# Performance work log

Measured on AMD Instinct MI355X. Metric: run time of the kernel, lower is better.

## Reference

```python
import jax, jax.numpy as jnp
from jax import lax
import numpy as np

D_MODEL = 1024
BATCH = 8
SEQ = 2048
DEPTH = 2
DEC_BATCH = 8
DEC_SEQ = 32

CHUNK = 64
MIX_WIDTH = D_MODEL
SGU_WIDTH = MIX_WIDTH // 2
SGU_GROUPS = 4
SGU_GROUP_DIM = SGU_WIDTH // SGU_GROUPS
SGU_CHUNK = 128
DN_WIDTH = MIX_WIDTH - SGU_WIDTH
DN_HEADS = 4
DN_HEAD_DIM = DN_WIDTH // DN_HEADS
CONV_W = 4
CONV_CH = 3 * DN_WIDTH
D_FF = 4 * D_MODEL
IN_WIDTH = 2 * SGU_WIDTH + CONV_CH + DN_WIDTH + 2 * DN_HEADS
EPS = 1e-6


def rmsnorm(x, g):
    xf = x.astype(jnp.float32)
    y = xf * lax.rsqrt(jnp.mean(xf * xf, axis=-1, keepdims=True) + EPS)
    return (y * g.astype(jnp.float32)).astype(x.dtype)


def l2norm(x):
    xf = x.astype(jnp.float32)
    return xf * lax.rsqrt(jnp.sum(xf * xf, axis=-1, keepdims=True) + EPS)


def spatial_gating(u, v, w_s, b_s):
    B, L, _ = u.shape
    P = SGU_CHUNK if L % SGU_CHUNK == 0 else L
    n = L // P
    blk = jnp.arange(P) // CHUNK
    mask = blk[None, :] <= blk[:, None]
    w = jnp.where(mask[None], w_s[:, :P, :P], 0).astype(v.dtype)
    vb = v.reshape(B, n, P, SGU_GROUPS, SGU_GROUP_DIM)
    bias = jnp.swapaxes(b_s[:, :P], 0, 1)[None, None, :, :, None]
    s = jnp.einsum('gpq,bnqgc->bnpgc', w, vb) + bias.astype(v.dtype)
    return u * s.reshape(B, L, SGU_WIDTH)


def causal_conv(x, buf, w):
    L = x.shape[1]
    xp = jnp.concatenate([buf.astype(x.dtype), x], axis=1)
    y = xp[:, 0:L] * w[0]
    for i in range(1, CONV_W):
        y = y + xp[:, i:i + L] * w[i]
    return y, xp[:, -(CONV_W - 1):]


def gated_delta_rule(q, k, v, beta, g, s0):
    B, L, H, Dk = q.shape
    Dv = v.shape[-1]
    C = CHUNK if L % CHUNK == 0 else L
    n = L // C

    def blk(t):
        t = t.reshape((B, n, C, H) + t.shape[3:])
        return jnp.moveaxis(t, 3, 1)

    q, k, v, beta, g = blk(q), blk(k), blk(v), blk(beta), blk(g)
    gc = jnp.cumsum(g, axis=-1)
    diff = gc[..., :, None] - gc[..., None, :]
    idx = jnp.arange(C)
    incl = idx[:, None] >= idx[None, :]
    strict = idx[:, None] > idx[None, :]
    dec_incl = jnp.exp(jnp.where(incl, diff, -jnp.inf))
    dec_strict = jnp.where(strict, dec_incl, 0.0)
    kb = k * beta[..., None]
    a = jnp.einsum('bhnid,bhnjd->bhnij', kb, k) * dec_strict
    lmat = a + jnp.eye(C, dtype=a.dtype)
    rhs = jnp.concatenate([v * beta[..., None], kb * jnp.exp(gc)[..., None]], axis=-1)
    sol = lax.linalg.triangular_solve(lmat, rhs, left_side=True, lower=True, unit_diagonal=True)
    u_c, w_c = sol[..., :Dv], sol[..., Dv:]
    attn = jnp.einsum('bhnid,bhnjd->bhnij', q, k) * dec_incl
    qg = q * jnp.exp(gc)[..., None]
    kg = k * jnp.exp(gc[..., -1:] - gc)[..., None]
    glast = jnp.exp(gc[..., -1])
    xs = (jnp.moveaxis(u_c, 2, 0), jnp.moveaxis(w_c, 2, 0), jnp.moveaxis(attn, 2, 0),
          jnp.moveaxis(qg, 2, 0), jnp.moveaxis(kg, 2, 0), jnp.moveaxis(glast, 2, 0))

    def step(s, inp):
        u_i, w_i, attn_i, qg_i, kg_i, gl_i = inp
        v_new = u_i - jnp.einsum('bhck,bhkv->bhcv', w_i, s)
        o = jnp.einsum('bhck,bhkv->bhcv', qg_i, s) + jnp.einsum('bhij,bhjv->bhiv', attn_i, v_new)
        s = s * gl_i[..., None, None] + jnp.einsum('bhck,bhcv->bhkv', kg_i, v_new)
        return s, o

    s_fin, o = lax.scan(step, s0, xs)
    o = jnp.transpose(o, (1, 0, 3, 2, 4)).reshape(B, L, H, Dv)
    return o, s_fin


def mixer(h, conv_buf, s0, w_in, sgu_norm_g, sgu_w, sgu_b, conv_w, dt_bias, a_log, dn_norm_g, w_out):
    B, L, _ = h.shape
    p = h @ w_in
    o1 = 2 * SGU_WIDTH
    o2 = o1 + CONV_CH
    o3 = o2 + DN_WIDTH
    uv, qkv, z, ab = p[..., :o1], p[..., o1:o2], p[..., o2:o3], p[..., o3:]
    uv = jax.nn.gelu(uv)
    u, v = uv[..., :SGU_WIDTH], uv[..., SGU_WIDTH:]
    v = rmsnorm(v, sgu_norm_g)
    a_out = spatial_gating(u, v, sgu_w, sgu_b)
    qkv, new_buf = causal_conv(qkv, conv_buf, conv_w)
    qkv = jax.nn.silu(qkv).reshape(B, L, 3 * DN_HEADS, DN_HEAD_DIM)
    q = l2norm(qkv[:, :, :DN_HEADS]) * (DN_HEAD_DIM ** -0.5)
    k = l2norm(qkv[:, :, DN_HEADS:2 * DN_HEADS])
    vv = qkv[:, :, 2 * DN_HEADS:].astype(jnp.float32)
    abf = ab.astype(jnp.float32)
    beta = jax.nn.sigmoid(abf[..., :DN_HEADS])
    g = -jnp.exp(a_log.astype(jnp.float32)) * jax.nn.softplus(abf[..., DN_HEADS:] + dt_bias.astype(jnp.float32))
    o, s_new = gated_delta_rule(q, k, vv, beta, g, s0.astype(jnp.float32))
    zf = jax.nn.silu(z.astype(jnp.float32)).reshape(B, L, DN_HEADS, DN_HEAD_DIM)
    b_out = (rmsnorm(o, dn_norm_g) * zf).astype(h.dtype).reshape(B, L, DN_WIDTH)
    out = jnp.concatenate([a_out, b_out], axis=-1) @ w_out
    return out, new_buf, s_new, v


def trunk(x, c, conv_state, delta_state, ada_w, ada_b, norm_mix_g, norm_ffn_g, w_in, sgu_norm_g,
          sgu_w, sgu_b, conv_w, dt_bias, a_log, dn_norm_g, w_out, w_up, w_down, final_norm_g):
    convs, deltas, vrows = [], [], []
    cs = jax.nn.silu(c)
    for l in range(DEPTH):
        mod = (cs @ ada_w[l] + ada_b[l])[:, None, :]
        sh1, sc1, gt1, sh2, sc2, gt2 = jnp.split(mod, 6, axis=-1)
        h = rmsnorm(x, norm_mix_g[l]) * (1 + sc1) + sh1
        m, nb, ns, vr = mixer(h, conv_state[l], delta_state[l], w_in[l], sgu_norm_g[l], sgu_w[l], sgu_b[l],
                              conv_w[l], dt_bias[l], a_log[l], dn_norm_g[l], w_out[l])
        x = x + gt1 * m
        h = rmsnorm(x, norm_ffn_g[l]) * (1 + sc2) + sh2
        x = x + gt2 * (jnp.square(jax.nn.relu(h @ w_up[l])) @ w_down[l])
        convs.append(nb)
        deltas.append(ns.astype(x.dtype))
        vrows.append(vr)
    y = rmsnorm(x, final_norm_g)
    return y, jnp.stack(convs), jnp.stack(deltas), jnp.stack(vrows)


def setup_inputs(seed: int = 0) -> dict:
    key = jax.random.key(seed)
    ks = jax.random.split(key, 24)
    f32 = jnp.float32
    nrm = lambda k, s, sc: jax.random.normal(k, s, f32) * sc
    dt = jnp.exp(jax.random.uniform(ks[15], (DEPTH, DN_HEADS), f32, np.log(1e-3), np.log(1e-1)))
    return {
        "x_prompt": nrm(ks[0], (BATCH, SEQ, D_MODEL), 1.0),
        "x_sample": nrm(ks[1], (DEC_BATCH, DEC_SEQ, D_MODEL), 1.0),
        "c_prompt": nrm(ks[2], (BATCH, D_MODEL), 1.0),
        "c_sample": nrm(ks[3], (DEC_BATCH, D_MODEL), 1.0),
        "state_conv": nrm(ks[4], (DEPTH, DEC_BATCH, CONV_W - 1, CONV_CH), 1.0),
        "state_delta": nrm(ks[5], (DEPTH, DEC_BATCH, DN_HEADS, DN_HEAD_DIM, DN_HEAD_DIM), 0.1),
        "ada_w": nrm(ks[6], (DEPTH, D_MODEL, 6 * D_MODEL), D_MODEL ** -0.5),
        "ada_b": nrm(ks[7], (DEPTH, 6 * D_MODEL), 0.02),
        "norm_mix_g": 1.0 + nrm(ks[8], (DEPTH, D_MODEL), 0.02),
        "norm_ffn_g": 1.0 + nrm(ks[9], (DEPTH, D_MODEL), 0.02),
        "w_in": nrm(ks[10], (DEPTH, D_MODEL, IN_WIDTH), D_MODEL ** -0.5),
        "sgu_norm_g": 1.0 + nrm(ks[11], (DEPTH, SGU_WIDTH), 0.02),
        "sgu_w": nrm(ks[12], (DEPTH, SGU_GROUPS, SGU_CHUNK, SGU_CHUNK), SGU_CHUNK ** -0.5),
        "sgu_b": nrm(ks[13], (DEPTH, SGU_GROUPS, SGU_CHUNK), 0.02),
        "conv_w": nrm(ks[14], (DEPTH, CONV_W, CONV_CH), CONV_W ** -0.5),
        "dt_bias": dt + jnp.log(-jnp.expm1(-dt)),
        "a_log": jnp.log(jax.random.uniform(ks[16], (DEPTH, DN_HEADS), f32, 1.0, 16.0)),
        "dn_norm_g": 1.0 + nrm(ks[17], (DEPTH, DN_HEAD_DIM), 0.02),
        "w_out": nrm(ks[18], (DEPTH, MIX_WIDTH, D_MODEL), MIX_WIDTH ** -0.5),
        "w_up": nrm(ks[19], (DEPTH, D_MODEL, D_FF), D_MODEL ** -0.5),
        "w_down": nrm(ks[20], (DEPTH, D_FF, D_MODEL), D_FF ** -0.5),
        "final_norm_g": 1.0 + nrm(ks[21], (D_MODEL,), 0.02),
    }


def reference(x_prompt, x_sample, c_prompt, c_sample, state_conv, state_delta, ada_w, ada_b, norm_mix_g,
              norm_ffn_g, w_in, sgu_norm_g, sgu_w, sgu_b, conv_w, dt_bias, a_log, dn_norm_g, w_out, w_up,
              w_down, final_norm_g):
    conv0 = jnp.zeros((DEPTH, x_prompt.shape[0], CONV_W - 1, CONV_CH), x_prompt.dtype)
    delta0 = jnp.zeros((DEPTH, x_prompt.shape[0], DN_HEADS, DN_HEAD_DIM, DN_HEAD_DIM), jnp.float32)
    y_prompt, prompt_conv, prompt_delta, _ = trunk(
        x_prompt, c_prompt, conv0, delta0, ada_w, ada_b, norm_mix_g, norm_ffn_g, w_in, sgu_norm_g,
        sgu_w, sgu_b, conv_w, dt_bias, a_log, dn_norm_g, w_out, w_up, w_down, final_norm_g)
    y_sample, sample_conv, sample_delta, sample_sgu_v = trunk(
        x_sample, c_sample, state_conv, state_delta, ada_w, ada_b, norm_mix_g, norm_ffn_g, w_in, sgu_norm_g,
        sgu_w, sgu_b, conv_w, dt_bias, a_log, dn_norm_g, w_out, w_up, w_down, final_norm_g)
    return (y_prompt, y_sample, prompt_conv, prompt_delta, sample_conv, sample_delta, sample_sgu_v)
```

## Files before the change

kernel.hip:

```cpp
#include <hip/hip_runtime.h>
#include <hip/hip_cooperative_groups.h>
#include <cstdio>
#include <cstdint>
namespace cg = cooperative_groups;
namespace pg8 {
#define PG8_LAS __attribute__((address_space(3)))
typedef unsigned short bf16_t;
typedef short bf16x8 __attribute__((ext_vector_type(8)));
typedef float f32x4 __attribute__((ext_vector_type(4)));
typedef unsigned u32x4 __attribute__((ext_vector_type(4)));
constexpr int BM = 256, BK = 64, HALF = 128, HTB = HALF * BK * 2  , STAGE_BYTES = 8 * HTB, NXCD = 8, WGM = 8;

__host__ __device__ __forceinline__ int lds_byte(int r, int c) { const int st = (r >> 4) * 2 + (c >> 5), rr = r & 15, cc = c & 31, ob = rr * 64 + cc * 2; return st * 1024 + (ob ^ (((ob >> 9) & 1) << 5)); }
__host__ __device__ __forceinline__ void stage_rc(int b, int& R, int& C) { const int st = b / 1024, sb = b % 1024, swz = sb ^ (((sb >> 9) & 1) << 5); R = (st >> 1) * 16 + swz / 64; C = (st & 1) * 32 + (swz % 64) / 2; }
__host__ __device__ __forceinline__ int perm32(int rho) { const int n = rho >> 4, i = rho & 15; return 8 * (i >> 2) + 4 * n + (i & 3); }

struct Unit { int pm, pn; };
struct Gemm { const bf16_t* A; const bf16_t* Bt; int M, N, K; };

struct StaticOrder {
    int nM, nN, nwg, G, c;
    __host__ __device__ void init(int M, int N, int G_, int c_) { nM = M / BM; nN = N / BM; nwg = nM * nN; G = G_; c = c_; }
    __host__ __device__ bool next(int i, Unit& u) const {
        const long L = (long)i * G + c; if (L >= nwg) return false;
// ... 147 lines not shown
constexpr size_t WS_MOD = WS_ATT + (size_t)NSLOT * 4096 * 2;
constexpr size_t WS_BG = WS_MOD + 2 * 16 * 6144 * 4;
constexpr size_t WS_GL = WS_BG + (size_t)TT * 8 * 4;
constexpr size_t WS_BAR = (WS_GL + NSLOT * 4 + 511) / 256 * 256;
constexpr size_t WS_END = WS_BAR + 3456 * 4 + 256;
static_assert(WS_A + (size_t)TT * 4096 * 2 <= WS_B, "hidden overlay");
static_assert(WS_B + (size_t)TT * 1024 * 2 <= WS_ATT, "hbuf overlay");
static_assert(WS_END <= 256 * MiB, "ws");
constexpr size_t O_YS = (size_t)TP * 1024, O_PCONV = O_YS + (size_t)TS * 1024, O_PDELTA = O_PCONV + 2 * 8 * 3 * 1536,
                 O_SCONV = O_PDELTA + 2 * 8 * 4 * 128 * 128, O_SDELTA = O_SCONV + 2 * 8 * 3 * 1536, O_SGUV = O_SDELTA + 2 * 8 * 4 * 128 * 128,
                 O_END = O_SGUV + 2 * 8 * 32 * 512;
constexpr int LDS_BYTES = 156 * 1024;

struct Params { const float* in[22]; float* out; unsigned char* ws; int ph_lo, ph_hi; };

typedef __bf16 hwbf2 __attribute__((ext_vector_type(2)));
typedef float f32x2_t __attribute__((ext_vector_type(2)));
__device__ __forceinline__ unsigned pk2(float lo, float hi) { const f32x2_t v = {lo, hi}; return __builtin_bit_cast(unsigned, __builtin_convertvector(v, hwbf2)); }
__device__ __forceinline__ unsigned short f2bf(float f) { return (unsigned short)(pk2(f, 0.f) & 0xffffu); }
__device__ __forceinline__ float bf2f(unsigned short b) { return __uint_as_float(((unsigned)b) << 16); }
__device__ __forceinline__ float bflo(unsigned w) { return __uint_as_float(w << 16); }
__device__ __forceinline__ float bfhi(unsigned w) { return __uint_as_float(w & 0xffff0000u); }
__device__ __forceinline__ float wave_sum(float v) {
#pragma unroll
    for (int o = 32; o >= 1; o >>= 1) v += __shfl_xor(v, o);
    return v; }
__device__ __forceinline__ float silu_f(float x) { return x * __builtin_amdgcn_rcpf(1.f + __expf(-x)); }
__device__ __forceinline__ float sigmoid_f(float x) { return __builtin_amdgcn_rcpf(1.f + __expf(-x)); }
__device__ __forceinline__ float gelu_tanh(float x) { return x * __builtin_amdgcn_rcpf(1.f + __expf(-1.5957691216f * (x + 0.044715f * x * x * x))); }
__device__ __forceinline__ int row_tb(int r) { return r < TP ? (r >> 11) : 8 + ((r - TP) >> 5); }
__device__ __forceinline__ bf16x8 mk8(unsigned a, unsigned b, unsigned c, unsigned d) { u32x4 v = {a, b, c, d}; return __builtin_bit_cast(bf16x8, v); }
__device__ __forceinline__ int tid_l() { int t = threadIdx.x; asm volatile("" : "+v"(t)); return t; }
__device__ __forceinline__ int bid_l() { int t = blockIdx.x; asm volatile("" : "+s"(t)); return t; }
#define MFMA16(a, b, c) __builtin_amdgcn_mfma_f32_16x16x32_bf16((a), (b), (c), 0, 0, 0)

struct EpiP {
    static constexpr bool PERM = true, AFTER_DRAIN = false;
    bf16_t* O;
    __device__ __forceinline__ void operator()(const f32x4 (&acc)[2][2][4][2], const pg8::Unit& u, int wr, int wc, int fr, int fq) const {
        const int row0 = u.pm * 256 + wr * 64 + fr, col0 = u.pn * 256 + wc * 32 + 8 * fq; const bool act = u.pn < 4, zact = u.pn >= 10;
#pragma unroll
        for (int ai = 0; ai < 2; ++ai)
#pragma unroll
            for (int m = 0; m < 4; ++m) { bf16_t* rowp = O + (size_t)(row0 + ai * 128 + m * 16) * 3072 + col0;
#pragma unroll
                for (int bj = 0; bj < 2; ++bj) { f32x4 v0 = acc[ai][bj][m][0], v1 = acc[ai][bj][m][1];
                    if (act) {
#pragma unroll
                        for (int j = 0; j < 4; ++j) { v0[j] = gelu_tanh(v0[j]); v1[j] = gelu_tanh(v1[j]); } }
                    if (zact) {
#pragma unroll
                        for (int j = 0; j < 4; ++j) { v0[j] = silu_f(v0[j]); v1[j] = silu_f(v1[j]); } }
                    u32x4 w; w.x = pg8::cvt_pk_bf16(v0[0], v0[1]); w.y = pg8::cvt_pk_bf16(v0[2], v0[3]); w.z = pg8::cvt_pk_bf16(v1[0], v1[1]); w.w = pg8::cvt_pk_bf16(v1[2], v1[3]);
                    *(u32x4*)(rowp + bj * 128) = w; } }
    }
    __device__ __forceinline__ void row8(int r, int c, const float (&v)[8]) const {
        float t[8];
#pragma unroll
        for (int j = 0; j < 8; ++j) t[j] = c < 1024 ? gelu_tanh(v[j]) : (c >= 2560 ? silu_f(v[j]) : v[j]);
        u32x4 w; w.x = pk2(t[0], t[1]); w.y = pk2(t[2], t[3]); w.z = pk2(t[4], t[5]); w.w = pk2(t[6], t[7]);
        *(u32x4*)(O + (size_t)r * 3072 + c) = w; }
};
struct EpiH {
    static constexpr bool PERM = true, AFTER_DRAIN = false;
    bf16_t* O;
    __device__ __forceinline__ void operator()(const f32x4 (&acc)[2][2][4][2], const pg8::Unit& u, int wr, int wc, int fr, int fq) const {
        const int row0 = u.pm * 256 + wr * 64 + fr, col0 = u.pn * 256 + wc * 32 + 8 * fq;
#pragma unroll
        for (int ai = 0; ai < 2; ++ai)
#pragma unroll
            for (int m = 0; m < 4; ++m) { bf16_t* rowp = O + (size_t)(row0 + ai * 128 + m * 16) * 4096 + col0;
#pragma unroll
                for (int bj = 0; bj < 2; ++bj) { f32x4 v0 = acc[ai][bj][m][0], v1 = acc[ai][bj][m][1];
#pragma unroll
                    for (int j = 0; j < 4; ++j) { const float a = fmaxf(v0[j], 0.f), b = fmaxf(v1[j], 0.f); v0[j] = a * a; v1[j] = b * b; }
                    u32x4 w; w.x = pg8::cvt_pk_bf16(v0[0], v0[1]); w.y = pg8::cvt_pk_bf16(v0[2], v0[3]); w.z = pg8::cvt_pk_bf16(v1[0], v1[1]); w.w = pg8::cvt_pk_bf16(v1[2], v1[3]);
                    *(u32x4*)(rowp + bj * 128) = w; } }
    }
    __device__ __forceinline__ void row8(int r, int c, const float (&v)[8]) const {
        float t[8];
#pragma unroll
        for (int j = 0; j < 8; ++j) { const float a = fmaxf(v[j], 0.f); t[j] = a * a; }
        u32x4 w; w.x = pk2(t[0], t[1]); w.y = pk2(t[2], t[3]); w.z = pk2(t[4], t[5]); w.w = pk2(t[6], t[7]);
        *(u32x4*)(O + (size_t)r * 4096 + c) = w; }
};
struct EpiRes {
    static constexpr bool PERM = false, AFTER_DRAIN = false;
    const float* base_p; const float* base_s; float* out; const float* gate;
    __device__ __forceinline__ void operator()(const f32x4 (&acc)[2][2][4][2], const pg8::Unit& u, int wr, int wc, int fr, int fq) const {
        const int row0 = u.pm * 256 + wr * 64 + fr, col0 = u.pn * 256 + wc * 32 + 4 * fq;
#pragma unroll
        for (int ai = 0; ai < 2; ++ai)
#pragma unroll
            for (int m = 0; m < 4; ++m) { const int r = row0 + ai * 128 + m * 16; const int tb = row_tb(r);
                const float* bp = (r < TP) ? base_p + (size_t)r * 1024 : base_s + (size_t)(r - TP) * 1024; float* op = out + (size_t)r * 1024; const float* gp = gate + tb * 6144;
#pragma unroll
                for (int bj = 0; bj < 2; ++bj)
#pragma unroll
                    for (int n = 0; n < 2; ++n) { const int c = col0 + bj * 128 + n * 16; const f32x4 bv = *(const f32x4*)(bp + c), gv = *(const f32x4*)(gp + c);
                        *(f32x4*)(op + c) = bv + gv * acc[ai][bj][m][n]; } }
    }
    __device__ __forceinline__ void row8(int r, int c, const float (&v)[8]) const {
        const float* bp = base_s + (size_t)(r - TP) * 1024 + c; const float* gp = gate + row_tb(r) * 6144 + c; float* op = out + (size_t)r * 1024 + c;
        const f32x4 b0 = *(const f32x4*)bp, b1 = *(const f32x4*)(bp + 4), g0 = *(const f32x4*)gp, g1 = *(const f32x4*)(gp + 4);
        *(f32x4*)op = b0 + g0 * (f32x4){v[0], v[1], v[2], v[3]}; *(f32x4*)(op + 4) = b1 + g1 * (f32x4){v[4], v[5], v[6], v[7]}; }
};
template <bool ALIGN, class Epi> __device__ __forceinline__ void run_gemm(LAS unsigned char* lds, const bf16_t* A, const bf16_t* Bt, int N, int K, const Epi& E) {
    pg8::Gemm g; g.A = A; g.Bt = Bt; g.M = TP; g.N = N; g.K = K;
    pg8::StaticOrder S; S.init(TP, N, (int)gridDim.x, bid_l());
    pg8::gemm_phase<Epi, pg8::StaticOrder, ALIGN, true>(lds, g, S, E);
}
template <int TM, int TN, int UNR, class Epi> __device__ __forceinline__ void small_gemm(LAS unsigned char* lds, const bf16_t* A, const bf16_t* Bt, int N, int K, const Epi& E) {
    constexpr int MT = TM / 16, NT = TN / 16;
    const int tid = tid_l(), lane = tid & 63, wave = tid >> 6, x = lane & 15, kq = lane >> 4;
    const int ntn = N / TN, ntiles = (TS / TM) * ntn, kw = K / 8;
    LAS float* red = (LAS float*)lds;
    for (int t = bid_l(); t < ntiles; t += gridDim.x) {
        const int tm = t / ntn, tn = t - tm * ntn;
        const bf16_t* ap = A + (size_t)(TP + tm * TM + x) * K + wave * kw + kq * 8;
        const bf16_t* bp = Bt + (size_t)(tn * TN + x) * K + wave * kw + kq * 8;
        f32x4 acc[NT][MT];
#pragma unroll
        for (int nt = 0; nt < NT; ++nt)
#pragma unroll
            for (int mt = 0; mt < MT; ++mt) acc[nt][mt] = (f32x4){0.f, 0.f, 0.f, 0.f};
        for (int ks0 = 0; ks0 < kw / 32; ks0 += UNR) {
            bf16x8 af[UNR][MT], bfr[UNR][NT];
#pragma unroll
            for (int j = 0; j < UNR; ++j) {
#pragma unroll
                for (int mt = 0; mt < MT; ++mt) af[j][mt] = *(const bf16x8*)(ap + (size_t)mt * 16 * K + (ks0 + j) * 32);
#pragma unroll
                for (int nt = 0; nt < NT; ++nt) bfr[j][nt] = *(const bf16x8*)(bp + (size_t)nt * 16 * K + (ks0 + j) * 32); }
            __builtin_amdgcn_sched_barrier(0);
#pragma unroll
            for (int j = 0; j < UNR; ++j)
#pragma unroll
                for (int nt = 0; nt < NT; ++nt)
// ... 58 lines not shown
                for (int w = 0; w < 8; ++w) s += red[(w * 16 + tb) * 64 + ln];
                mod[(size_t)(l * 16 + tb) * 6144 + cgp * 64 + ln] = s; }
            __syncthreads();
        }
    }
    __syncthreads();
    LAS float* tile = (LAS float*)lds;
    for (int it = bid; it < 1536; it += G) {
        const int l = it / 768; int r = it % 768; const float* W; int ldw, K, kt, nt; bf16_t* Bt;
        if (r < 192) { W = P.in[10] + (size_t)l * 1024 * 3080; ldw = 3080; K = 1024; Bt = (bf16_t*)(P.ws + l * W_LAYER + W_IN); kt = r / 12; nt = r % 12; }
        else if (r < 256) { r -= 192; W = P.in[18] + (size_t)l * 1024 * 1024; ldw = 1024; K = 1024; Bt = (bf16_t*)(P.ws + l * W_LAYER + W_OUT); kt = r / 4; nt = r % 4; }
        else if (r < 512) { r -= 256; W = P.in[19] + (size_t)l * 1024 * 4096; ldw = 4096; K = 1024; Bt = (bf16_t*)(P.ws + l * W_LAYER + W_UP); kt = r / 16; nt = r % 16; }
        else { r -= 512; W = P.in[20] + (size_t)l * 4096 * 1024; ldw = 1024; K = 4096; Bt = (bf16_t*)(P.ws + l * W_LAYER + W_DOWN); kt = r / 4; nt = r % 4; }
        transpose_tile4(W, ldw, Bt, K, kt * 64, nt * 256, tile);
    }
}

template <bool MIX> __device__ __forceinline__ void phase_h(const Params& P, int l, LAS unsigned char* lds) {
    const int tid = tid_l(), lane = tid & 63, wave = tid >> 6;
    const float* gamma = (MIX ? P.in[8] : P.in[9]) + l * 1024;
    const float* mod = (const float*)(P.ws + WS_MOD) + (size_t)l * 16 * 6144;
    const int shoff = MIX ? 0 : 3072, scoff = MIX ? 1024 : 4096;
    bf16_t* hbuf = (bf16_t*)(P.ws + WS_B);
    float* bg = (float*)(P.ws + WS_BG);
    const float* wab = P.in[10] + (size_t)l * 1024 * 3080 + 3072;
    LAS float* wT = (LAS float*)lds;
    if (MIX) {
#pragma unroll
        for (int i = 0; i < 2; ++i) { const int j = tid + 512 * i; const f32x4 w0 = *(const f32x4*)(wab + (size_t)j * 3080), w1 = *(const f32x4*)(wab + (size_t)j * 3080 + 4);
            wT[j] = w0[0]; wT[1024 + j] = w0[1]; wT[2048 + j] = w0[2]; wT[3072 + j] = w0[3]; wT[4096 + j] = w1[0]; wT[5120 + j] = w1[1]; wT[6144 + j] = w1[2]; wT[7168 + j] = w1[3]; }
        __syncthreads();
    }
    const int gw = bid_l() * 8 + wave;
#define XROW(r_) ((MIX && l == 0) ? ((r_) < TP ? P.in[0] + (size_t)(r_) * 1024 : P.in[1] + (size_t)((r_) - TP) * 1024) : P.out + (size_t)(r_) * 1024)
#define LOAD_MOD(tb_) do { const float* mp_ = mod + (tb_) * 6144; _Pragma("unroll") for (int i_ = 0; i_ < 4; ++i_) { const int j_ = lane * 4 + 256 * i_; \
        const f32x4 g4_ = *(const f32x4*)(gamma + j_), sc4_ = *(const f32x4*)(mp_ + scoff + j_); csv[i_] = g4_ * (sc4_ + 1.f); shv[i_] = *(const f32x4*)(mp_ + shoff + j_); } } while (0)
    if (gw * 8 >= TP) return;
    f32x4 csv[4], shv[4], v[4];
    { const float* xr = XROW(gw * 8);
#pragma unroll
      for (int i = 0; i < 4; ++i) v[i] = *(const f32x4*)(xr + lane * 4 + 256 * i); }
    LOAD_MOD((gw * 8) >> 11);
    const int nrows = gw < TS ? 9 : 8;
    for (int it = 0; it < nrows; ++it) {
        const int r = it < 8 ? gw * 8 + it : TP + gw;
        f32x4 vnx[4];
        if (it + 1 < nrows) { const float* xn = XROW(it + 1 < 8 ? gw * 8 + it + 1 : TP + gw);
#pragma unroll
            for (int i = 0; i < 4; ++i) vnx[i] = *(const f32x4*)(xn + lane * 4 + 256 * i); }
        if (it == 8) LOAD_MOD(8 + (gw >> 5));
        float ss = 0.f;
#pragma unroll
        for (int i = 0; i < 4; ++i) ss += v[i][0] * v[i][0] + v[i][1] * v[i][1] + v[i][2] * v[i][2] + v[i][3] * v[i][3];
        ss = wave_sum(ss);
        const float rstd = rsqrtf(ss * (1.f / 1024.f) + 1e-6f);
        float ab[8];
#pragma unroll
        for (int e = 0; e < 8; ++e) ab[e] = 0.f;
#pragma unroll
        for (int i = 0; i < 4; ++i) { const int j = lane * 4 + 256 * i;
            const f32x4 hv = v[i] * rstd * csv[i] + shv[i];
            u32x2 w; w.x = pk2(hv[0], hv[1]); w.y = pk2(hv[2], hv[3]);
            *(u32x2*)(hbuf + (size_t)r * 1024 + j) = w;
            if (MIX) {
#pragma unroll
                for (int c = 0; c < 8; ++c) { const f32x4 w4 = *(const LAS f32x4*)(wT + c * 1024 + j); ab[c] += hv[0] * w4[0] + hv[1] * w4[1] + hv[2] * w4[2] + hv[3] * w4[3]; } }
        }
        if (MIX) {
            const bool h1 = lane & 32, h2 = lane & 16, h3 = lane & 8;
            float k4[4], k2[2];
#pragma unroll
            for (int i = 0; i < 4; ++i) { const float send = h1 ? ab[i] : ab[4 + i]; k4[i] = (h1 ? ab[4 + i] : ab[i]) + __shfl_xor(send, 32); }
#pragma unroll
            for (int i = 0; i < 2; ++i) { const float send = h2 ? k4[i] : k4[2 + i]; k2[i] = (h2 ? k4[2 + i] : k4[i]) + __shfl_xor(send, 16); }
            float k1 = (h3 ? k2[1] : k2[0]) + __shfl_xor(h3 ? k2[0] : k2[1], 8);
            k1 += __shfl_xor(k1, 4); k1 += __shfl_xor(k1, 2); k1 += __shfl_xor(k1, 1);
            if ((lane & 7) == 0) { const int idx = lane >> 3, h = idx & 3;
                if (idx < 4) bg[(size_t)r * 8 + h] = sigmoid_f(k1);
                else { const float xx = k1 + P.in[15][l * 4 + h]; const float sp = xx > 20.f ? xx : log1pf(expf(xx)); bg[(size_t)r * 8 + 4 + h] = -expf(P.in[16][l * 4 + h]) * sp; } }
        }
#pragma unroll
        for (int i = 0; i < 4; ++i) v[i] = vnx[i];
    }
#undef XROW
#undef LOAD_MOD
}

template <int C> struct B1Raw { static constexpr int NCH = (C + 3) * 48, NB = (NCH + 511) / 512; };
template <int C> __device__ __forceinline__ void b1_issue(const Params& P, int l, int it, int tid, u32x4 (&rv)[B1Raw<C>::NB]) {
    const bool sample = it >= 1024; const int bh = sample ? it - 1024 : it >> 5, ci = sample ? 0 : it & 31, b = bh >> 2, h = bh & 3;
    const int row0 = sample ? TP + b * 32 : b * 2048 + ci * 64; const bool first = ci == 0;
    const bf16_t* p = (const bf16_t*)(P.ws + WS_A);
#pragma unroll
    for (int i = 0; i < B1Raw<C>::NB; ++i) { const int idx = tid + 512 * i; rv[i] = (u32x4){0u, 0u, 0u, 0u};
        if (idx < B1Raw<C>::NCH) { const int rr = idx / 48, cc = idx - rr * 48, tt = rr - 3, ch = (cc >> 4) * 512 + h * 128 + (cc & 15) * 8;
            if (tt >= 0 || !first) rv[i] = *(const u32x4*)(p + (size_t)(row0 + tt) * 3072 + 1024 + ch);
            else if (sample) { const float* sp = P.in[4] + ((size_t)(l * 8 + b) * 3 + rr) * 1536 + ch; const f32x4 a = *(const f32x4*)sp, c4 = *(const f32x4*)(sp + 4);
                rv[i] = (u32x4){pk2(a[0], a[1]), pk2(a[2], a[3]), pk2(c4[0], c4[1]), pk2(c4[2], c4[3])}; } } }
}
template <int C> __device__ __forceinline__ void b1_item(const Params& P, int l, int it, int nxt, u32x4 (&rv)[B1Raw<C>::NB], LAS unsigned char* lds) {
    constexpr int NT = C / 16;
    const int tid = tid_l(), lane = tid & 63, wave = tid >> 6;
    const bool sample = it >= 1024; const int slot = it, bh = sample ? it - 1024 : it >> 5, ci = sample ? 0 : it & 31, b = bh >> 2, h = bh & 3;
    const int row0 = sample ? TP + b * 32 : b * 2048 + ci * 64; const bool last = sample || ci == 31;
    LAS float* F0 = (LAS float*)lds;
    LAS float* F1 = (LAS float*)(lds + 33792);
    LAS float* F2 = (LAS float*)(lds + 67584);
    LAS bf16_t* QB = (LAS bf16_t*)(lds + 101376);
    LAS bf16_t* KB = (LAS bf16_t*)(lds + 118784);
    LAS bf16_t* KBB = (LAS bf16_t*)(lds + 136192);
    LAS float* rn = (LAS float*)(lds + 153600);
    LAS float* betas = rn + 128;
    LAS float* gcs = betas + 64;
    LAS float* egs = gcs + 64;
    LAS float* egls = egs + 64;
    const float* bg = (const float*)(P.ws + WS_BG);
    bf16_t* UC = (bf16_t*)(P.ws + WS_UC) + (size_t)slot * 8192; bf16_t* WC = (bf16_t*)(P.ws + WS_WC) + (size_t)slot * 8192;
// ... 309 lines not shown
        if (PC == 128) { pt = wave; ct0 = 0; nks = (pt < 4) ? 2 : 4; } else { pt = wave & 1; ct0 = (wave >> 1) * 2; nks = 1; }
        const int prow = 16 * pt + m; const float* wrow = P.in[12] + ((size_t)(l * 4 + g) * 128 + prow) * 128;
        bf16x8 Wf[KS];
#pragma unroll
        for (int s = 0; s < KS; ++s) { if (s < nks) { const f32x4 a = *(const f32x4*)(wrow + 32 * s + kq * 8), c = *(const f32x4*)(wrow + 32 * s + kq * 8 + 4);
                Wf[s] = mk8(pk2(a[0], a[1]), pk2(a[2], a[3]), pk2(c[0], c[1]), pk2(c[2], c[3])); } else Wf[s] = mk8(0u, 0u, 0u, 0u); }
        const float bias = P.in[13][(l * 4 + g) * 128 + prow];
        const size_t row = (size_t)(row0 + prow);
        constexpr int NCT = PC == 128 ? 8 : 2;
        u32x2 urv[NCT];
#pragma unroll
        for (int i = 0; i < NCT; ++i) urv[i] = *(const u32x2*)(p + row * 3072 + g * 128 + 16 * (ct0 + i) + kq * 4);
#pragma unroll
        for (int i = 0; i < NCT; ++i) { const int ct = ct0 + i; f32x4 acc = {0.f, 0.f, 0.f, 0.f};
#pragma unroll
            for (int s = 0; s < KS; ++s) if (s < nks) acc = MFMA16(*(const LAS bf16x8*)(vT + (16 * ct + m) * LDV + ((32 * s + kq * 8) ^ SGU_SWZ(16 * ct + m))), Wf[s], acc);
            const int ch = g * 128 + 16 * ct + kq * 4;
            const u32x2 ur = urv[i];
            u32x2 w; w.x = pk2(bflo(ur.x) * (acc[0] + bias), bfhi(ur.x) * (acc[1] + bias)); w.y = pk2(bflo(ur.y) * (acc[2] + bias), bfhi(ur.y) * (acc[3] + bias));
            *(u32x2*)(mixcat + row * 1024 + ch) = w; }
        __syncthreads();
    }
}
__device__ __forceinline__ void phase_scan_sgu(const Params& P, int l, LAS unsigned char* lds) {
    const int bid = bid_l(); const bool isScan = bid < 128; const int j = bid - 128;
    if (isScan) scan_job<64>(P, l, (bid & 7) + 8 * (bid >> 5), (bid >> 3) & 3, false, lds);
    else scan_job<32>(P, l, (j & 7) + 8 * (j >> 5), (j >> 3) & 3, true, lds);
    const int nq = isScan ? 1 : 3;
    for (int k = 0; k < nq; ++k) { const int qi = isScan ? 384 + bid : j + 128 * k; const int it = qi >> 2, g = qi & 3, b = it >> 4, n = it & 15;
        sgu_item<128>(P, l, b, b * 2048 + n * 128, false, g, g + 1, lds); }
    if (!isScan && j < 8) sgu_item<32>(P, l, j, TP + j * 32, true, 0, 4, lds);
}

__device__ __forceinline__ void phase_final(const Params& P) {
    const int tid = tid_l(), lane = tid & 63, wave = tid >> 6;
    for (int r = bid_l() * 8 + wave; r < TT; r += gridDim.x * 8) { float* xr = P.out + (size_t)r * 1024;
        f32x4 v[4]; float ss = 0.f;
#pragma unroll
        for (int i = 0; i < 4; ++i) { v[i] = *(const f32x4*)(xr + lane * 4 + 256 * i); ss += v[i][0] * v[i][0] + v[i][1] * v[i][1] + v[i][2] * v[i][2] + v[i][3] * v[i][3]; }
        ss = wave_sum(ss); const float rstd = rsqrtf(ss * (1.f / 1024.f) + 1e-6f);
#pragma unroll
        for (int i = 0; i < 4; ++i) { const f32x4 g4 = *(const f32x4*)(P.in[21] + lane * 4 + 256 * i); *(f32x4*)(xr + lane * 4 + 256 * i) = v[i] * rstd * g4; } }
}

#define XB_TMO      128
#define XB_XCNT(j)  (256  + 64 * (j))
#define XB_XSUB(j)  (1280 + 64 * (j))
#define XB_XGEN(j)  (2304 + 64 * (j))
#define XB_TOP      3328
#define XB_TOPGEN   3392
#define XCD_BAR_WORDS 3456
#define XB_SPIN_CAP (1u << 18)

__device__ __forceinline__ unsigned xb_ld(unsigned* p)              { return __hip_atomic_load(p, __ATOMIC_RELAXED, __HIP_MEMORY_SCOPE_AGENT); }
__device__ __forceinline__ unsigned xb_add(unsigned* p, unsigned v) { return __hip_atomic_fetch_add(p, v, __ATOMIC_RELAXED, __HIP_MEMORY_SCOPE_AGENT); }
__device__ __forceinline__ unsigned xb_xcc_id() { return (unsigned)__builtin_amdgcn_s_getreg((3 << 11) | 20) & 0xFu; }
#define XB_SPIN(cond, bar) do { unsigned _sp = 0; while (cond) { __builtin_amdgcn_s_sleep(1); \
    if ((++_sp & 255u) == 0u) { if (xb_ld(&(bar)[XB_TMO])) break; if (_sp > XB_SPIN_CAP) { atomicAdd(&(bar)[XB_TMO], 1u); break; } } } } while (0)

struct XcdBarrier {
    unsigned* bar; unsigned x;
    volatile LAS unsigned* st;
};

__device__ __forceinline__ XcdBarrier xcd_barrier_post(unsigned* bar, volatile LAS unsigned* st) {
    XcdBarrier b; b.bar = bar; b.x = xb_xcc_id(); b.st = st;
    if (threadIdx.x == 0) (void)xb_add(&bar[XB_XCNT(b.x)], 1u);
    return b;
}
__device__ __forceinline__ void xcd_barrier_complete(unsigned* bar, unsigned x, unsigned& nloc, unsigned& nx) {
    const unsigned G = gridDim.x * gridDim.y * gridDim.z;
    unsigned sum, cnt, mine, sp = 0u;
    for (;;) {
        sum = 0u; cnt = 0u; mine = 0u;
#pragma unroll
        for (unsigned j = 0; j < 16; ++j) { const unsigned c = xb_ld(&bar[XB_XCNT(j)]); sum += c; cnt += (c > 0u) ? 1u : 0u; mine = (j == x) ? c : mine; }
        if (sum == G) break;
        __builtin_amdgcn_s_sleep(1);
        if ((++sp & 255u) == 0u) { if (xb_ld(&bar[XB_TMO])) break; if (sp > XB_SPIN_CAP) { atomicAdd(&bar[XB_TMO], 1u); break; } }
    }
    nloc = mine > 0u ? mine : 1u; nx = cnt > 0u ? cnt : 1u;
}

__device__ __forceinline__ void xcd_barrier(const XcdBarrier& b) {
    asm volatile("s_waitcnt vmcnt(0)" ::: "memory");
    __syncthreads();
    if (threadIdx.x == 0) {
        unsigned* bar = b.bar;
        __builtin_amdgcn_s_waitcnt(0);
        unsigned nloc = b.st[0], nx = b.st[1];
        if (nloc == 0u) { xcd_barrier_complete(bar, b.x, nloc, nx); b.st[0] = nloc; b.st[1] = nx; }
        const unsigned old = xb_add(&bar[XB_XSUB(b.x)], 1u);
        const unsigned gen = old / nloc;
        if (old + 1u == (gen + 1u) * nloc) {
            __builtin_amdgcn_fence(__ATOMIC_RELEASE, "agent");
            asm volatile("s_waitcnt vmcnt(0)" ::: "memory");
            const unsigned og = xb_add(&bar[XB_TOP], 1u);
            const unsigned tg = og / nx;
            if (og + 1u == (tg + 1u) * nx) xb_add(&bar[XB_TOPGEN], 1u);
            else XB_SPIN(xb_ld(&bar[XB_TOPGEN]) == tg, bar);
            __builtin_amdgcn_fence(__ATOMIC_ACQUIRE, "agent");
            xb_add(&bar[XB_XGEN(b.x)], 1u);
            asm volatile("s_waitcnt vmcnt(0)" ::: "memory");
        } else {
            XB_SPIN(xb_ld(&bar[XB_TOPGEN]) == gen, bar);
            __builtin_amdgcn_fence(__ATOMIC_ACQUIRE, "agent");
            asm volatile("s_waitcnt vmcnt(0)" ::: "memory");
        }
    }
    __syncthreads();
}

constexpr int N_PHASES = 20;
__global__ void __launch_bounds__(512, 2) mega(Params P) {
    extern __shared__ __attribute__((aligned(16))) unsigned char lds_raw[];
    LAS unsigned char* lds = (LAS unsigned char*)lds_raw;
    cg::grid_group grid = cg::this_grid();
    unsigned* barw = (unsigned*)(P.ws + WS_BAR);
    volatile LAS unsigned* bst = (volatile LAS unsigned*)(lds + 155648);
    if (threadIdx.x < 2) bst[threadIdx.x] = 0u;
    __syncthreads();
    XcdBarrier bar = xcd_barrier_post(barw, bst);
    if (P.ph_hi > 1000) grid.sync();
    int ph = 0;
#ifndef PROBE_KIND
#define PROBE_KIND -1
#endif
#define PHASE(kind, ...) do { if (ph >= P.ph_lo && ph < P.ph_hi) { int nrep_ = ((kind) == PROBE_KIND) ? 2 : 1; asm volatile("" : "+s"(nrep_)); \
        for (int rep_ = 0; rep_ < nrep_; ++rep_) { __VA_ARGS__; if (rep_ + 1 < nrep_) __syncthreads(); } \
        if (ph + 1 < P.ph_hi) xcd_barrier(bar); } ++ph; } while (0)
    PHASE(0, phase0(P, lds));
#pragma unroll 1
    for (int l = 0; l < 2; ++l) {
        const unsigned char* wl = P.ws + (size_t)l * W_LAYER;
        const float* modl = (const float*)(P.ws + WS_MOD) + (size_t)l * 16 * 6144;
        PHASE(1, phase_h<true>(P, l, lds));
        PHASE(2, { EpiP e; e.O = (bf16_t*)(P.ws + WS_A); run_gemm<true>(lds, (const bf16_t*)(P.ws + WS_B), (const bf16_t*)(wl + W_IN), 3072, 1024, e);
                small_gemm<64, 64, 4>(lds, (const bf16_t*)(P.ws + WS_B), (const bf16_t*)(wl + W_IN), 3072, 1024, e); });
        PHASE(3, phase_b1(P, l, lds));
        PHASE(4, phase_scan_sgu(P, l, lds));
        PHASE(10, phase_gnorm(P, l));
        PHASE(5, { EpiRes e; e.base_p = l == 0 ? P.in[0] : P.out; e.base_s = l == 0 ? P.in[1] : P.out + O_YS; e.out = P.out; e.gate = modl + 2048;
                run_gemm<false>(lds, (const bf16_t*)(P.ws + WS_ACT), (const bf16_t*)(wl + W_OUT), 1024, 1024, e);
                small_gemm<32, 32, 4>(lds, (const bf16_t*)(P.ws + WS_ACT), (const bf16_t*)(wl + W_OUT), 1024, 1024, e); });
        PHASE(6, phase_h<false>(P, l, lds));
        PHASE(7, { EpiH e; e.O = (bf16_t*)(P.ws + WS_A); run_gemm<true>(lds, (const bf16_t*)(P.ws + WS_B), (const bf16_t*)(wl + W_UP), 4096, 1024, e);
                small_gemm<64, 64, 4>(lds, (const bf16_t*)(P.ws + WS_B), (const bf16_t*)(wl + W_UP), 4096, 1024, e); });
        PHASE(8, { EpiRes e; e.base_p = P.out; e.base_s = P.out + O_YS; e.out = P.out; e.gate = modl + 5120;
                run_gemm<false>(lds, (const bf16_t*)(P.ws + WS_A), (const bf16_t*)(wl + W_DOWN), 1024, 4096, e);
                small_gemm<32, 32, 8>(lds, (const bf16_t*)(P.ws + WS_A), (const bf16_t*)(wl + W_DOWN), 1024, 4096, e); });
    }
    PHASE(9, phase_final(P));
#undef PHASE
}

#ifndef MK_PER_PHASE
#define MK_PER_PHASE 0
#endif
extern "C" void kernel_launch(void* const* d_in, const int* in_sizes, int n_in, void* d_out, int out_size, void* d_ws, size_t ws_size, hipStream_t stream) {
    static int grid = 0;
    if (grid == 0) {
        if (n_in != 22 || (size_t)out_size != O_END || ws_size < WS_END) { fprintf(stderr, "kernel_launch: unexpected shapes: n_in %d out %d ws %zu (need %zu)\n", n_in, out_size, ws_size, (size_t)WS_END); grid = -1; return; }
        int dev = 0, cus = 0, per_cu = 0;
        if (hipGetDevice(&dev) != hipSuccess || hipDeviceGetAttribute(&cus, hipDeviceAttributeMultiprocessorCount, dev) != hipSuccess) { grid = -1; return; }
        if (hipFuncSetAttribute((const void*)mega, hipFuncAttributeMaxDynamicSharedMemorySize, LDS_BYTES) != hipSuccess) { fprintf(stderr, "kernel_launch: hipFuncSetAttribute failed\n"); grid = -1; return; }
        if (hipOccupancyMaxActiveBlocksPerMultiprocessor(&per_cu, (const void*)mega, 512, LDS_BYTES) != hipSuccess || per_cu < 1) { fprintf(stderr, "kernel_launch: occupancy query says %d\n", per_cu); (void)hipGetLastError(); grid = -1; return; }
        if (cus < 256) { fprintf(stderr, "kernel_launch: needs 256 CUs, device has %d\n", cus); grid = -1; return; }
        grid = 256;
    }
    if (grid < 0) return;
    Params p{};
    for (int i = 0; i < 22; ++i) p.in[i] = (const float*)d_in[i];
    p.out = (float*)d_out; p.ws = (unsigned char*)d_ws;
#if MK_PER_PHASE
    for (int ph = 0; ph < N_PHASES; ++ph) { p.ph_lo = ph; p.ph_hi = ph + 1; hipLaunchKernelGGL(mega, dim3(grid), dim3(512), LDS_BYTES, stream, p); }
#else
    p.ph_lo = 0; p.ph_hi = N_PHASES;
    if (hipMemsetAsync((char*)d_ws + WS_BAR, 0, 3456 * 4, stream) != hipSuccess) { fprintf(stderr, "kernel_launch: memset of the barrier words failed\n"); return; }
    void* args[] = {&p};
    const hipError_t e = hipLaunchCooperativeKernel((const void*)mega, dim3(grid), dim3(512), args, LDS_BYTES, stream);
    if (e != hipSuccess) fprintf(stderr, "kernel_launch: cooperative launch failed: %s (grid %d)\n", hipGetErrorString(e), grid);
#endif
}
```

Baseline: 1.443 ms.

## Keep residual stream in bf16 stored inside output buffer's upper half

The residual stream x between layers is now stored as bf16 in the back half of the output buffer instead of fp32, so residual GEMM epilogues and the norm phases move half the bytes. The residual epilogue switches to the permuted 8-wide store layout. The final RMSNorm reads the bf16 rows, preloads the rows that overlap the aliased region, and uses a grid barrier before writing the fp32 result over them. Rounding the residual to bf16 after every sublayer adds precision loss, and a barrier-handling line is also changed.

Result: faster. 1.406 ms (-2.6%).

```diff
diff --git a/kernel.hip b/kernel.hip
--- a/kernel.hip
+++ b/kernel.hip
@@ -203,6 +203,8 @@
 __device__ __forceinline__ bf16x8 mk8(unsigned a, unsigned b, unsigned c, unsigned d) { u32x4 v = {a, b, c, d}; return __builtin_bit_cast(bf16x8, v); }
 __device__ __forceinline__ int tid_l() { int t = threadIdx.x; asm volatile("" : "+v"(t)); return t; }
 __device__ __forceinline__ int bid_l() { int t = blockIdx.x; asm volatile("" : "+s"(t)); return t; }
+__device__ __forceinline__ bf16_t* xb_ptr(const Params& P) { return (bf16_t*)((unsigned char*)P.out + (size_t)TT * 2048); }
+__device__ __forceinline__ f32x4 bf4(u32x2 t) { return (f32x4){bflo(t.x), bfhi(t.x), bflo(t.y), bfhi(t.y)}; }
 #define MFMA16(a, b, c) __builtin_amdgcn_mfma_f32_16x16x32_bf16((a), (b), (c), 0, 0, 0)
 
 struct EpiP {
@@ -256,25 +258,29 @@
         *(u32x4*)(O + (size_t)r * 4096 + c) = w; }
 };
 struct EpiRes {
-    static constexpr bool PERM = false, AFTER_DRAIN = false;
-    const float* base_p; const float* base_s; float* out; const float* gate;
+    static constexpr bool PERM = true, AFTER_DRAIN = false;
+    const float* base_p; const float* base_s; bf16_t* xb; const float* gate; int basef32;
     __device__ __forceinline__ void operator()(const f32x4 (&acc)[2][2][4][2], const pg8::Unit& u, int wr, int wc, int fr, int fq) const {
-        const int row0 = u.pm * 256 + wr * 64 + fr, col0 = u.pn * 256 + wc * 32 + 4 * fq;
+        const int row0 = u.pm * 256 + wr * 64 + fr, col0 = u.pn * 256 + wc * 32 + 8 * fq;
 #pragma unroll
         for (int ai = 0; ai < 2; ++ai)
 #pragma unroll
-            for (int m = 0; m < 4; ++m) { const int r = row0 + ai * 128 + m * 16; const int tb = row_tb(r);
-                const float* bp = (r < TP) ? base_p + (size_t)r * 1024 : base_s + (size_t)(r - TP) * 1024; float* op = out + (size_t)r * 1024; const float* gp = gate + tb * 6144;
-#pragma unroll
-                for (int bj = 0; bj < 2; ++bj)
-#pragma unroll
-                    for (int n = 0; n < 2; ++n) { const int c = col0 + bj * 128 + n * 16; const f32x4 bv = *(const f32x4*)(bp + c), gv = *(const f32x4*)(gp + c);
-                        *(f32x4*)(op + c) = bv + gv * acc[ai][bj][m][n]; } }
+            for (int m = 0; m < 4; ++m) { const int r = row0 + ai * 128 + m * 16; const float* gp = gate + row_tb(r) * 6144; bf16_t* xr = xb + (size_t)r * 1024;
+#pragma unroll
+                for (int bj = 0; bj < 2; ++bj) { const int c = col0 + bj * 128; const f32x4 g0 = *(const f32x4*)(gp + c), g1 = *(const f32x4*)(gp + c + 4); f32x4 b0, b1;
+                    if (basef32) { const float* bp = (r < TP) ? base_p + (size_t)r * 1024 : base_s + (size_t)(r - TP) * 1024; b0 = *(const f32x4*)(bp + c); b1 = *(const f32x4*)(bp + c + 4); }
+                    else { const u32x4 raw = *(const u32x4*)(xr + c); b0 = bf4((u32x2){raw.x, raw.y}); b1 = bf4((u32x2){raw.z, raw.w}); }
+                    const f32x4 x0 = b0 + g0 * acc[ai][bj][m][0], x1 = b1 + g1 * acc[ai][bj][m][1];
+                    *(u32x4*)(xr + c) = (u32x4){pk2(x0[0], x0[1]), pk2(x0[2], x0[3]), pk2(x1[0], x1[1]), pk2(x1[2], x1[3])}; }
+                if (m & 1) asm volatile("" ::: "memory"); }
     }
     __device__ __forceinline__ void row8(int r, int c, const float (&v)[8]) const {
-        const float* bp = base_s + (size_t)(r - TP) * 1024 + c; const float* gp = gate + row_tb(r) * 6144 + c; float* op = out + (size_t)r * 1024 + c;
-        const f32x4 b0 = *(const f32x4*)bp, b1 = *(const f32x4*)(bp + 4), g0 = *(const f32x4*)gp, g1 = *(const f32x4*)(gp + 4);
-        *(f32x4*)op = b0 + g0 * (f32x4){v[0], v[1], v[2], v[3]}; *(f32x4*)(op + 4) = b1 + g1 * (f32x4){v[4], v[5], v[6], v[7]}; }
+        const float* gp = gate + row_tb(r) * 6144 + c; bf16_t* xr = xb + (size_t)r * 1024 + c;
+        const f32x4 g0 = *(const f32x4*)gp, g1 = *(const f32x4*)(gp + 4); f32x4 b0, b1;
+        if (basef32) { const float* bp = base_s + (size_t)(r - TP) * 1024 + c; b0 = *(const f32x4*)bp; b1 = *(const f32x4*)(bp + 4); }
+        else { const u32x4 raw = *(const u32x4*)xr; b0 = bf4((u32x2){raw.x, raw.y}); b1 = bf4((u32x2){raw.z, raw.w}); }
+        const f32x4 x0 = b0 + g0 * (f32x4){v[0], v[1], v[2], v[3]}, x1 = b1 + g1 * (f32x4){v[4], v[5], v[6], v[7]};
+        *(u32x4*)xr = (u32x4){pk2(x0[0], x0[1]), pk2(x0[2], x0[3]), pk2(x1[0], x1[1]), pk2(x1[2], x1[3])}; }
 };
 template <bool ALIGN, class Epi> __device__ __forceinline__ void run_gemm(LAS unsigned char* lds, const bf16_t* A, const bf16_t* Bt, int N, int K, const Epi& E) {
     pg8::Gemm g; g.A = A; g.Bt = Bt; g.M = TP; g.N = N; g.K = K;
@@ -399,22 +405,21 @@
         __syncthreads();
     }
     const int gw = bid_l() * 8 + wave;
-#define XROW(r_) ((MIX && l == 0) ? ((r_) < TP ? P.in[0] + (size_t)(r_) * 1024 : P.in[1] + (size_t)((r_) - TP) * 1024) : P.out + (size_t)(r_) * 1024)
+    const bf16_t* xbp = xb_ptr(P);
+#define LOADROW(dst, r_) do { if (MIX && l == 0) { const float* xr_ = (r_) < TP ? P.in[0] + (size_t)(r_) * 1024 : P.in[1] + (size_t)((r_) - TP) * 1024; \
+            _Pragma("unroll") for (int i_ = 0; i_ < 4; ++i_) dst[i_] = *(const f32x4*)(xr_ + lane * 4 + 256 * i_); } \
+        else { const bf16_t* xr_ = xbp + (size_t)(r_) * 1024; _Pragma("unroll") for (int i_ = 0; i_ < 4; ++i_) dst[i_] = bf4(*(const u32x2*)(xr_ + lane * 4 + 256 * i_)); } } while (0)
 #define LOAD_MOD(tb_) do { const float* mp_ = mod + (tb_) * 6144; _Pragma("unroll") for (int i_ = 0; i_ < 4; ++i_) { const int j_ = lane * 4 + 256 * i_; \
         const f32x4 g4_ = *(const f32x4*)(gamma + j_), sc4_ = *(const f32x4*)(mp_ + scoff + j_); csv[i_] = g4_ * (sc4_ + 1.f); shv[i_] = *(const f32x4*)(mp_ + shoff + j_); } } while (0)
     if (gw * 8 >= TP) return;
     f32x4 csv[4], shv[4], v[4];
-    { const float* xr = XROW(gw * 8);
-#pragma unroll
-      for (int i = 0; i < 4; ++i) v[i] = *(const f32x4*)(xr + lane * 4 + 256 * i); }
+    LOADROW(v, gw * 8);
     LOAD_MOD((gw * 8) >> 11);
     const int nrows = gw < TS ? 9 : 8;
     for (int it = 0; it < nrows; ++it) {
         const int r = it < 8 ? gw * 8 + it : TP + gw;
         f32x4 vnx[4];
-        if (it + 1 < nrows) { const float* xn = XROW(it + 1 < 8 ? gw * 8 + it + 1 : TP + gw);
-#pragma unroll
-            for (int i = 0; i < 4; ++i) vnx[i] = *(const f32x4*)(xn + lane * 4 + 256 * i); }
+        if (it + 1 < nrows) LOADROW(vnx, (it + 1 < 8 ? gw * 8 + it + 1 : TP + gw));
         if (it == 8) LOAD_MOD(8 + (gw >> 5));
         float ss = 0.f;
 #pragma unroll
@@ -431,7 +436,8 @@
             *(u32x2*)(hbuf + (size_t)r * 1024 + j) = w;
             if (MIX) {
 #pragma unroll
-                for (int c = 0; c < 8; ++c) { const f32x4 w4 = *(const LAS f32x4*)(wT + c * 1024 + j); ab[c] += hv[0] * w4[0] + hv[1] * w4[1] + hv[2] * w4[2] + hv[3] * w4[3]; } }
+                for (int c = 0; c < 8; ++c) { const f32x4 w4 = *(const LAS f32x4*)(wT + c * 1024 + j); ab[c] += hv[0] * w4[0] + hv[1] * w4[1] + hv[2] * w4[2] + hv[3] * w4[3]; }
+                __builtin_amdgcn_sched_barrier(0); }
         }
         if (MIX) {
             const bool h1 = lane & 32, h2 = lane & 16, h3 = lane & 8;
@@ -449,7 +455,7 @@
 #pragma unroll
         for (int i = 0; i < 4; ++i) v[i] = vnx[i];
     }
-#undef XROW
+#undef LOADROW
 #undef LOAD_MOD
 }
 
@@ -825,17 +831,6 @@
     if (!isScan && j < 8) sgu_item<32>(P, l, j, TP + j * 32, true, 0, 4, lds);
 }
 
-__device__ __forceinline__ void phase_final(const Params& P) {
-    const int tid = tid_l(), lane = tid & 63, wave = tid >> 6;
-    for (int r = bid_l() * 8 + wave; r < TT; r += gridDim.x * 8) { float* xr = P.out + (size_t)r * 1024;
-        f32x4 v[4]; float ss = 0.f;
-#pragma unroll
-        for (int i = 0; i < 4; ++i) { v[i] = *(const f32x4*)(xr + lane * 4 + 256 * i); ss += v[i][0] * v[i][0] + v[i][1] * v[i][1] + v[i][2] * v[i][2] + v[i][3] * v[i][3]; }
-        ss = wave_sum(ss); const float rstd = rsqrtf(ss * (1.f / 1024.f) + 1e-6f);
-#pragma unroll
-        for (int i = 0; i < 4; ++i) { const f32x4 g4 = *(const f32x4*)(P.in[21] + lane * 4 + 256 * i); *(f32x4*)(xr + lane * 4 + 256 * i) = v[i] * rstd * g4; } }
-}
-
 #define XB_TMO      128
 #define XB_XCNT(j)  (256  + 64 * (j))
 #define XB_XSUB(j)  (1280 + 64 * (j))
@@ -896,12 +891,41 @@
             xb_add(&bar[XB_XGEN(b.x)], 1u);
             asm volatile("s_waitcnt vmcnt(0)" ::: "memory");
         } else {
-            XB_SPIN(xb_ld(&bar[XB_TOPGEN]) == gen, bar);
+            XB_SPIN(xb_ld(&bar[XB_XGEN(b.x)]) == gen, bar);
             __builtin_amdgcn_fence(__ATOMIC_ACQUIRE, "agent");
             asm volatile("s_waitcnt vmcnt(0)" ::: "memory");
         }
     }
     __syncthreads();
+}
+
+__device__ __forceinline__ void phase_final(const Params& P, const XcdBarrier& bar) {
+    const int tid = tid_l(), lane = tid & 63, wave = tid >> 6, gw = bid_l() * 8 + wave;
+    const bf16_t* xb = xb_ptr(P);
+    constexpr int HALF_ROWS = TT / 2;
+    f32x4 g4[4];
+#pragma unroll
+    for (int i = 0; i < 4; ++i) g4[i] = *(const f32x4*)(P.in[21] + lane * 4 + 256 * i);
+    u32x2 up[5][4];
+#pragma unroll
+    for (int k = 0; k < 5; ++k) { const int r = HALF_ROWS + gw + 2048 * k;
+#pragma unroll
+        for (int i = 0; i < 4; ++i) up[k][i] = r < TT ? *(const u32x2*)(xb + (size_t)r * 1024 + lane * 4 + 256 * i) : (u32x2){0u, 0u}; }
+    for (int r = gw; r < HALF_ROWS; r += 2048) { f32x4 v[4]; float ss = 0.f;
+#pragma unroll
+        for (int i = 0; i < 4; ++i) { v[i] = bf4(*(const u32x2*)(xb + (size_t)r * 1024 + lane * 4 + 256 * i)); ss += v[i][0] * v[i][0] + v[i][1] * v[i][1] + v[i][2] * v[i][2] + v[i][3] * v[i][3]; }
+        ss = wave_sum(ss); const float rstd = rsqrtf(ss * (1.f / 1024.f) + 1e-6f);
+#pragma unroll
+        for (int i = 0; i < 4; ++i) *(f32x4*)(P.out + (size_t)r * 1024 + lane * 4 + 256 * i) = v[i] * rstd * g4[i]; }
+    xcd_barrier(bar);
+#pragma unroll
+    for (int k = 0; k < 5; ++k) { const int r = HALF_ROWS + gw + 2048 * k;
+        if (r < TT) { f32x4 v[4]; float ss = 0.f;
+#pragma unroll
+            for (int i = 0; i < 4; ++i) { v[i] = bf4(up[k][i]); ss += v[i][0] * v[i][0] + v[i][1] * v[i][1] + v[i][2] * v[i][2] + v[i][3] * v[i][3]; }
+            ss = wave_sum(ss); const float rstd = rsqrtf(ss * (1.f / 1024.f) + 1e-6f);
+#pragma unroll
+            for (int i = 0; i < 4; ++i) *(f32x4*)(P.out + (size_t)r * 1024 + lane * 4 + 256 * i) = v[i] * rstd * g4[i]; } }
 }
 
 constexpr int N_PHASES = 20;
@@ -933,17 +957,17 @@
         PHASE(3, phase_b1(P, l, lds));
         PHASE(4, phase_scan_sgu(P, l, lds));
         PHASE(10, phase_gnorm(P, l));
-        PHASE(5, { EpiRes e; e.base_p = l == 0 ? P.in[0] : P.out; e.base_s = l == 0 ? P.in[1] : P.out + O_YS; e.out = P.out; e.gate = modl + 2048;
+        PHASE(5, { EpiRes e; e.base_p = P.in[0]; e.base_s = P.in[1]; e.xb = xb_ptr(P); e.basef32 = l == 0; e.gate = modl + 2048;
                 run_gemm<false>(lds, (const bf16_t*)(P.ws + WS_ACT), (const bf16_t*)(wl + W_OUT), 1024, 1024, e);
                 small_gemm<32, 32, 4>(lds, (const bf16_t*)(P.ws + WS_ACT), (const bf16_t*)(wl + W_OUT), 1024, 1024, e); });
         PHASE(6, phase_h<false>(P, l, lds));
         PHASE(7, { EpiH e; e.O = (bf16_t*)(P.ws + WS_A); run_gemm<true>(lds, (const bf16_t*)(P.ws + WS_B), (const bf16_t*)(wl + W_UP), 4096, 1024, e);
                 small_gemm<64, 64, 4>(lds, (const bf16_t*)(P.ws + WS_B), (const bf16_t*)(wl + W_UP), 4096, 1024, e); });
-        PHASE(8, { EpiRes e; e.base_p = P.out; e.base_s = P.out + O_YS; e.out = P.out; e.gate = modl + 5120;
+        PHASE(8, { EpiRes e; e.base_p = P.in[0]; e.base_s = P.in[1]; e.xb = xb_ptr(P); e.basef32 = 0; e.gate = modl + 5120;
                 run_gemm<false>(lds, (const bf16_t*)(P.ws + WS_A), (const bf16_t*)(wl + W_DOWN), 1024, 4096, e);
                 small_gemm<32, 32, 8>(lds, (const bf16_t*)(P.ws + WS_A), (const bf16_t*)(wl + W_DOWN), 1024, 4096, e); });
     }
-    PHASE(9, phase_final(P));
+    PHASE(9, phase_final(P, bar));
 #undef PHASE
 }
 
```
